# Kernel tuning notes

Hardware: AMD Instinct MI355X
Metric: run time of the kernel (lower is better)

Reference implementation:

```python
"""Hybrid decoder layer (DEPTH post-norm DeepNorm layers), parallel head groups.

Per layer (x: (BATCH, SEQ, D_MODEL) float32, positions: (BATCH, SEQ) int32):
  x <- LN1(alpha*x + 0.5*SwiGLU_1(x))                      macaron half-step FFN
  x <- LN2(alpha*x + W_out[Retention(x) || DiffAttn(x)])    parallel head groups
  x <- LN3(alpha*x + 0.5*SwiGLU_2(x))                      macaron half-step FFN
One combined input projection W_in feeds both head groups; its columns are
partitioned into [ret q|k|v|gate , diff q|k|v]. Retention runs in chunkwise-
recurrent form with multi-scale per-head decay and its own xPos-style rotation;
differential attention uses rotary (theta=10000) and is evaluated causally in
128-query blocks. Output: (BATCH, SEQ, D_MODEL).
"""
import math
import jax, jax.numpy as jnp
from jax import lax
import numpy as np

D_MODEL = 1024
BATCH = 4
SEQ = 8192
DEPTH = 1

HEAD_DIM = 64
RET_HEADS = 8
RET_WIDTH = RET_HEADS * HEAD_DIM
DIFF_HEADS = 4
DIFF_VDIM = 2 * HEAD_DIM
DIFF_WIDTH = DIFF_HEADS * DIFF_VDIM
MIX_WIDTH = RET_WIDTH + DIFF_WIDTH
DIFF_QK_WIDTH = 2 * DIFF_HEADS * HEAD_DIM
IN_WIDTH = 4 * RET_WIDTH + 2 * DIFF_QK_WIDTH + DIFF_WIDTH
D_FF = 2816
CHUNK = 128
Q_BLOCK = 128
ROPE_THETA = 10000.0
RET_THETA = 10000.0
LN_EPS = 1e-5
NORM_EPS = 1e-6
DEEPNORM_ALPHA = (2.0 * DEPTH) ** 0.25
DEEPNORM_BETA = (8.0 * DEPTH) ** -0.25


F32 = jnp.float32


def layer_norm(x, w, b):
    xf = x.astype(F32)
    mu = xf.mean(-1, keepdims=True)
    var = jnp.square(xf - mu).mean(-1, keepdims=True)
    y = (xf - mu) * lax.rsqrt(var + LN_EPS) * w.astype(F32) + b.astype(F32)
    return y.astype(x.dtype)


def swiglu(x, w_gate, w_up, w_down):
    return (jax.nn.silu(x @ w_gate) * (x @ w_up)) @ w_down


def rotary(x, positions):
    d = x.shape[-1]
    inv = 1.0 / (ROPE_THETA ** (jnp.arange(0, d, 2, dtype=F32) / d))
    ang = positions.astype(F32)[..., None] * inv
    c = jnp.cos(ang)[:, :, None, :]
    s = jnp.sin(ang)[:, :, None, :]
    x1, x2 = jnp.split(x.astype(F32), 2, axis=-1)
    return jnp.concatenate([x1 * c - x2 * s, x1 * s + x2 * c], axis=-1)


def retention_rotate(x, positions):
    d = x.shape[-1]
    inv = 1.0 / (RET_THETA ** jnp.linspace(0.0, 1.0, d // 2, dtype=F32))
    ang = positions.astype(F32)[..., None] * inv
    c = jnp.cos(ang)[:, :, None, :]
    s = jnp.sin(ang)[:, :, None, :]
    xf = x.astype(F32)
    xe, xo = xf[..., 0::2], xf[..., 1::2]
    return jnp.stack([xe * c - xo * s, xo * c + xe * s], axis=-1).reshape(xf.shape)


def retention_chunkwise(q, k, v):
    B, S, H, d = q.shape
    n_chunks = S // CHUNK
    log_g = jnp.log(1.0 - 2.0 ** (-5.0 - jnp.arange(H, dtype=F32)))
    idx = jnp.arange(CHUNK, dtype=F32)
    rel = idx[:, None] - idx[None, :]
    intra_decay = jnp.where(rel >= 0, jnp.exp(log_g[:, None, None] * jnp.maximum(rel, 0.0)), 0.0)
    q_decay = jnp.exp(log_g[:, None] * (idx + 1.0))
    k_decay = jnp.exp(log_g[:, None] * (CHUNK - 1.0 - idx))
    chunk_decay = jnp.exp(log_g * CHUNK)

    def to_chunks(t):
        return t.reshape(B, n_chunks, CHUNK, H, d).transpose(1, 0, 3, 2, 4)

    def step(state, inp):
        qi, ki, vi = inp
        scores = jnp.einsum('bhid,bhjd->bhij', qi, ki) * intra_decay
        intra = jnp.einsum('bhij,bhje->bhie', scores, vi)
        cross = jnp.einsum('bhid,bhde->bhie', qi, state) * q_decay[None, :, :, None]
        new_state = state * chunk_decay[None, :, None, None] + jnp.einsum('bhjd,hj,bhje->bhde', ki, k_decay, vi)
        return new_state, intra + cross

    state0 = jnp.zeros((B, H, d, d), F32)
    _, out = lax.scan(step, state0, (to_chunks(q), to_chunks(k), to_chunks(v)))
    return out.transpose(1, 0, 3, 2, 4).reshape(B, S, H, d)


def diff_attention(q, k, v, lam):
    B, S, H2, d = q.shape
    H = H2 // 2
    n_blk = S // Q_BLOCK
    scale = d ** -0.5
    key_pos = jnp.arange(S)
    qb = q.reshape(B, n_blk, Q_BLOCK, H2, d).transpose(1, 0, 3, 2, 4)

    def block(args):
        qi, start = args
        s = jnp.einsum('bhqd,bkhd->bhqk', qi, k) * scale
        qpos = start + jnp.arange(Q_BLOCK)
        s = jnp.where(key_pos[None, :] <= qpos[:, None], s, -jnp.inf)
        p = jax.nn.softmax(s, axis=-1).reshape(B, H, 2, Q_BLOCK, S)
        a = p[:, :, 0] - lam * p[:, :, 1]
        return jnp.einsum('bhqk,bkhe->bqhe', a, v)

    out = lax.map(block, (qb, jnp.arange(n_blk) * Q_BLOCK))
    return out.transpose(1, 0, 2, 3, 4).reshape(B, S, H, 2 * d)


def head_layernorm(y, w):
    B, S, H, e = y.shape
    mu = y.mean(-1, keepdims=True)
    var = jnp.square(y - mu).mean(-1, keepdims=True)
    return ((y - mu) * lax.rsqrt(var + NORM_EPS)).reshape(B, S, H * e) * w.astype(F32)


def head_rmsnorm(y, w):
    B, S, H, e = y.shape
    yn = y * lax.rsqrt(jnp.square(y).mean(-1, keepdims=True) + NORM_EPS)
    return yn.reshape(B, S, H * e) * w.astype(F32)


def token_mixer(x, positions, w_in, ret_norm_w, lq1, lk1, lq2, lk2, diff_norm_w, w_out, lambda_init):
    B, S, _ = x.shape
    h = x @ w_in
    splits = np.cumsum([RET_WIDTH] * 4 + [DIFF_QK_WIDTH] * 2)
    rq, rk, rv, rg, dq, dk, dv = jnp.split(h, splits, axis=-1)
    rq = retention_rotate(rq.reshape(B, S, RET_HEADS, HEAD_DIM), positions)
    rk = retention_rotate(rk.reshape(B, S, RET_HEADS, HEAD_DIM), positions) * (HEAD_DIM ** -0.5)
    rv = rv.reshape(B, S, RET_HEADS, HEAD_DIM).astype(F32)
    ret = retention_chunkwise(rq, rk, rv)
    ret = jax.nn.silu(rg.astype(F32)) * head_layernorm(ret, ret_norm_w)
    dq = rotary(dq.reshape(B, S, 2 * DIFF_HEADS, HEAD_DIM), positions)
    dk = rotary(dk.reshape(B, S, 2 * DIFF_HEADS, HEAD_DIM), positions)
    dv = dv.reshape(B, S, DIFF_HEADS, DIFF_VDIM).astype(F32)
    lam = (jnp.exp(jnp.sum(lq1.astype(F32) * lk1.astype(F32)))
           - jnp.exp(jnp.sum(lq2.astype(F32) * lk2.astype(F32))) + lambda_init)
    dif = diff_attention(dq, dk, dv, lam)
    dif = head_rmsnorm(dif, diff_norm_w) * (1.0 - lambda_init)
    merged = jnp.concatenate([ret, dif], axis=-1).astype(x.dtype)
    return merged @ w_out


def setup_inputs(seed: int = 0) -> dict:
    key = jax.random.key(seed)
    ks = jax.random.split(key, 24)
    L = DEPTH

    def nrm(k, shape, scale):
        return jax.random.normal(k, shape, F32) * scale

    def gain(k, n):
        return 1.0 + 0.02 * jax.random.normal(k, (L, n), F32)

    beta = DEEPNORM_BETA
    x = jax.random.normal(ks[0], (BATCH, SEQ, D_MODEL), F32)
    positions = jnp.broadcast_to(jnp.arange(SEQ, dtype=jnp.int32), (BATCH, SEQ))
    col_scale = np.ones((IN_WIDTH,), np.float32)
    col_scale[2 * RET_WIDTH:3 * RET_WIDTH] = beta
    col_scale[4 * RET_WIDTH + 2 * DIFF_QK_WIDTH:] = beta
    w_in = nrm(ks[1], (L, D_MODEL, IN_WIDTH), D_MODEL ** -0.5) * jnp.asarray(col_scale)
    return {
        'x': x,
        'positions': positions,
        'ffn1_w_gate': nrm(ks[2], (L, D_MODEL, D_FF), beta * D_MODEL ** -0.5),
        'ffn1_w_up': nrm(ks[3], (L, D_MODEL, D_FF), beta * D_MODEL ** -0.5),
        'ffn1_w_down': nrm(ks[4], (L, D_FF, D_MODEL), beta * D_FF ** -0.5),
        'ln1_w': gain(ks[5], D_MODEL),
        'ln1_b': nrm(ks[6], (L, D_MODEL), 0.02),
        'w_in': w_in,
        'ret_norm_w': gain(ks[7], RET_WIDTH),
        'diff_lambda_q1': nrm(ks[8], (L, HEAD_DIM), 0.1),
        'diff_lambda_k1': nrm(ks[9], (L, HEAD_DIM), 0.1),
        'diff_lambda_q2': nrm(ks[10], (L, HEAD_DIM), 0.1),
        'diff_lambda_k2': nrm(ks[11], (L, HEAD_DIM), 0.1),
        'diff_norm_w': gain(ks[12], DIFF_WIDTH),
        'w_out': nrm(ks[13], (L, MIX_WIDTH, D_MODEL), beta * MIX_WIDTH ** -0.5),
        'ln2_w': gain(ks[14], D_MODEL),
        'ln2_b': nrm(ks[15], (L, D_MODEL), 0.02),
        'ffn2_w_gate': nrm(ks[16], (L, D_MODEL, D_FF), beta * D_MODEL ** -0.5),
        'ffn2_w_up': nrm(ks[17], (L, D_MODEL, D_FF), beta * D_MODEL ** -0.5),
        'ffn2_w_down': nrm(ks[18], (L, D_FF, D_MODEL), beta * D_FF ** -0.5),
        'ln3_w': gain(ks[19], D_MODEL),
        'ln3_b': nrm(ks[20], (L, D_MODEL), 0.02),
    }


def reference(x, positions, ffn1_w_gate, ffn1_w_up, ffn1_w_down, ln1_w, ln1_b,
              w_in, ret_norm_w, diff_lambda_q1, diff_lambda_k1, diff_lambda_q2, diff_lambda_k2,
              diff_norm_w, w_out, ln2_w, ln2_b, ffn2_w_gate, ffn2_w_up, ffn2_w_down, ln3_w, ln3_b):
    alpha = DEEPNORM_ALPHA
    for l in range(DEPTH):
        lambda_init = 0.8 - 0.6 * math.exp(-0.3 * l)
        x = layer_norm(alpha * x + 0.5 * swiglu(x, ffn1_w_gate[l], ffn1_w_up[l], ffn1_w_down[l]), ln1_w[l], ln1_b[l])
        mix = token_mixer(x, positions, w_in[l], ret_norm_w[l], diff_lambda_q1[l], diff_lambda_k1[l],
                          diff_lambda_q2[l], diff_lambda_k2[l], diff_norm_w[l], w_out[l], lambda_init)
        x = layer_norm(alpha * x + mix, ln2_w[l], ln2_b[l])
        x = layer_norm(alpha * x + 0.5 * swiglu(x, ffn2_w_gate[l], ffn2_w_up[l], ffn2_w_down[l]), ln3_w[l], ln3_b[l])
    return x
```

## Files before the change

### kernel.hip

```cpp
#include <hip/hip_runtime.h>
#include <cstdio>
#include <cstdint>
namespace pg8 {
#define PG8_LAS __attribute__((address_space(3)))
typedef unsigned short bf16_t;
typedef short bf16x8 __attribute__((ext_vector_type(8)));
typedef float f32x4 __attribute__((ext_vector_type(4)));
typedef unsigned u32x4 __attribute__((ext_vector_type(4)));
constexpr int BM = 256, BK = 64, HALF = 128, HTB = HALF * BK * 2  , STAGE_BYTES = 8 * HTB, NXCD = 8, WGM = 8;

__host__ __device__ __forceinline__ int lds_byte(int r, int c) { const int st = (r >> 4) * 2 + (c >> 5), rr = r & 15, cc = c & 31, ob = rr * 64 + cc * 2; return st * 1024 + (ob ^ (((ob >> 9) & 1) << 5)); }
__host__ __device__ __forceinline__ void stage_rc(int b, int& R, int& C) { const int st = b / 1024, sb = b % 1024, swz = sb ^ (((sb >> 9) & 1) << 5); R = (st >> 1) * 16 + swz / 64; C = (st & 1) * 32 + (swz % 64) / 2; }
__host__ __device__ __forceinline__ int perm32(int rho) { const int n = rho >> 4, i = rho & 15; return 8 * (i >> 2) + 4 * n + (i & 3); }

struct Unit { int pm, pn; };
struct Gemm { const bf16_t* A; const bf16_t* Bt; int M, N, K; };

struct StaticOrder {
    int nM, nN, nwg, G, c;
    __host__ __device__ void init(int M, int N, int G_, int c_) { nM = M / BM; nN = N / BM; nwg = nM * nN; G = G_; c = c_; }
    __host__ __device__ bool next(int i, Unit& u) const {
        const long L = (long)i * G + c; if (L >= nwg) return false;
        int wgid = (int)L; { const int q = nwg / NXCD, r = nwg % NXCD, xcd = wgid % NXCD, off = wgid / NXCD; wgid = (xcd < r ? xcd * (q + 1) : r * (q + 1) + (xcd - r) * q) + off; }
        const int nig = WGM * nN, gid = wgid / nig, fm = gid * WGM, gsz = (nM - fm) < WGM ? (nM - fm) : WGM;
        u.pm = fm + ((wgid % nig) % gsz); u.pn = (wgid % nig) / gsz; return true;
    }
    __device__ __forceinline__ void a_ready(const Unit&) const {}
    __device__ __forceinline__ void done(const Unit&) const {}
};

__device__ __forceinline__ unsigned cvt_pk_bf16(float lo, float hi) { unsigned r; asm volatile("v_cvt_pk_bf16_f32 %0, %1, %2" : "=v"(r) : "v"(lo), "v"(hi)); return r; }
typedef float f32x2 __attribute__((ext_vector_type(2)));
__device__ __forceinline__ f32x2 gelu_pk(f32x2 v) {
    const f32x2 av = __builtin_elementwise_abs(v), d = av * 0.2316418882f + 1.0f;
    f32x2 t; t.x = __builtin_amdgcn_rcpf(d.x); t.y = __builtin_amdgcn_rcpf(d.y);
    f32x2 q = t * 0.5307027145f + (-0.7265760135f); q = q * t + 0.7107068705f; q = q * t + (-0.142248368f); q = q * t + 0.127414796f; q = q * t;
    const f32x2 s = (v * v) * (-0.72134752044f);
    f32x2 e; e.x = __builtin_amdgcn_exp2f(s.x); e.y = __builtin_amdgcn_exp2f(s.y);
    const f32x2 m = v * (q * e), r = v - m;
    f32x2 o; o.x = v.x < 0.f ? m.x : r.x; o.y = v.y < 0.f ? m.y : r.y; return o;
}

struct EpiSwiGLU {
    static constexpr bool PERM = true, AFTER_DRAIN = false;
    bf16_t* O; int ldc;
    __device__ __forceinline__ void operator()(const f32x4 (&acc)[2][2][4][2], const Unit& u, int wr, int wc, int fr, int fq) const {
        const int row0 = u.pm * BM + wr * 64 + fr, col0 = u.pn * HALF + wc * 32 + 8 * fq;
#pragma unroll
        for (int ai = 0; ai < 2; ++ai)
#pragma unroll
            for (int m = 0; m < 4; ++m) { bf16_t* rowp = O + (size_t)(row0 + ai * HALF + m * 16) * ldc + col0;
                f32x4 h[2];
#pragma unroll
                for (int n = 0; n < 2; ++n) { const f32x4 g = acc[ai][0][m][n], up = acc[ai][1][m][n];
#pragma unroll
                    for (int e = 0; e < 4; ++e) { const float ex = __builtin_amdgcn_exp2f(g[e] * -1.4426950408889634f); h[n][e] = g[e] * up[e] * __builtin_amdgcn_rcpf(1.0f + ex); } }
                u32x4 w; w.x = cvt_pk_bf16(h[0][0], h[0][1]); w.y = cvt_pk_bf16(h[0][2], h[0][3]); w.z = cvt_pk_bf16(h[1][0], h[1][1]); w.w = cvt_pk_bf16(h[1][2], h[1][3]);
                *(u32x4*)rowp = w; }
    }
};
struct EpiRes {
    static constexpr bool PERM = true, AFTER_DRAIN = false;
    const float* base; float* out; float alpha, scale;
    __device__ __forceinline__ void operator()(const f32x4 (&acc)[2][2][4][2], const Unit& u, int wr, int wc, int fr, int fq) const {
        const int row0 = u.pm * BM + wr * 64 + fr, col0 = u.pn * BM + wc * 32 + 8 * fq;
#pragma unroll
        for (int ai = 0; ai < 2; ++ai)
#pragma unroll
            for (int m = 0; m < 4; ++m) { const size_t off = (size_t)(row0 + ai * HALF + m * 16) * 1024 + col0;
#pragma unroll
                for (int bj = 0; bj < 2; ++bj) { const f32x4 b0 = *(const f32x4*)(base + off + bj * HALF), b1 = *(const f32x4*)(base + off + bj * HALF + 4);
                    *(f32x4*)(out + off + bj * HALF) = b0 * alpha + acc[ai][bj][m][0] * scale; *(f32x4*)(out + off + bj * HALF + 4) = b1 * alpha + acc[ai][bj][m][1] * scale; } }
    }
};
struct EpiWin {
    static constexpr bool PERM = true, AFTER_DRAIN = false;
    bf16_t* O; const float* tab; float c2;
    __device__ __forceinline__ void operator()(const f32x4 (&acc)[2][2][4][2], const Unit& u, int wr, int wc, int fr, int fq) const {
        const int row0 = u.pm * BM + wr * 64 + fr, colt = u.pn * BM, sec = colt >> 9, col0 = colt + wc * 32 + 8 * fq;
        const bool rot = (sec == 0 || sec == 1 || sec == 4 || sec == 5);
        const int fbase = (sec >= 4 ? 32 : 0) + 16 * (wc & 1) + 4 * fq;
        const float sc = (sec == 1) ? 0.125f : (sec == 4 ? c2 : 1.0f);
        bf16_t* obase = (sec < 4) ? O : O + (size_t)32768 * 2048 + (size_t)(sec - 4) * 32768 * 512 - (size_t)sec * 512; const int ldo = (sec < 4) ? 2048 : 512;
#pragma unroll
        for (int ai = 0; ai < 2; ++ai)
#pragma unroll
            for (int m = 0; m < 4; ++m) { const int row = row0 + ai * HALF + m * 16;
                f32x4 cs0 = (f32x4){1.f, 0.f, 1.f, 0.f}, cs1 = cs0;
                if (rot) { const f32x4* tp = (const f32x4*)(tab + ((size_t)row * 64 + fbase) * 2); cs0 = tp[0]; cs1 = tp[1]; }
                bf16_t* rowp = obase + (size_t)row * ldo + col0;
#pragma unroll
                for (int bj = 0; bj < 2; ++bj) { const f32x4 v0 = acc[ai][bj][m][0], v1 = acc[ai][bj][m][1];
                    const float a0 = v0[0] * cs0[0] - v0[1] * cs0[1], a1 = v0[1] * cs0[0] + v0[0] * cs0[1];
                    const float a2 = v0[2] * cs0[2] - v0[3] * cs0[3], a3 = v0[3] * cs0[2] + v0[2] * cs0[3];
                    const float a4 = v1[0] * cs1[0] - v1[1] * cs1[1], a5 = v1[1] * cs1[0] + v1[0] * cs1[1];
                    const float a6 = v1[2] * cs1[2] - v1[3] * cs1[3], a7 = v1[3] * cs1[2] + v1[2] * cs1[3];
                    u32x4 w; w.x = cvt_pk_bf16(a0 * sc, a1 * sc); w.y = cvt_pk_bf16(a2 * sc, a3 * sc); w.z = cvt_pk_bf16(a4 * sc, a5 * sc); w.w = cvt_pk_bf16(a6 * sc, a7 * sc);
                    *(u32x4*)(rowp + bj * HALF) = w; } }
    }
};

template <class Epi, class Sched, bool ALIGN_EPI = false, bool SP2 = false>
__device__ __forceinline__ void gemm_phase(PG8_LAS unsigned char* lds, const Gemm g, const Sched& S, const Epi& E) {
    const int tid = threadIdx.x, wid = __builtin_amdgcn_readfirstlane(tid >> 6), lane = tid & 63, wr = wid >> 2, wc = wid & 3, fr = lane & 15, fq = lane >> 4;
    const int K = g.K, nt = K / BK;
    unsigned voffA[2], voffB[2];
// ... 251 lines not shown
    VRD(0); SBAR(); float sacc=(P0[0]+P0[1]); \
    GAPA(C0=__builtin_amdgcn_mfma_f32_32x32x16_bf16(kf[0],qr[0],negm,0,0,0), P0[2],P0[3],P0[4],P0[5],     pw0[0]=PKW(P0,0), pw0[1]=PKW(P0,2), pw0); \
    VRD(4); SBAR(); GAPA(C1=__builtin_amdgcn_mfma_f32_32x32x16_bf16(kf[1],qr[0],negm,0,0,0), P0[6],P0[7],P0[8],P0[9],     pw0[2]=PKW(P0,4), pw0[3]=PKW(P0,6), pw0); \
    VRD(1); SBAR(); GAPA(C0=__builtin_amdgcn_mfma_f32_32x32x16_bf16(kf[2],qr[1],C0,0,0,0),   P0[10],P0[11],P0[12],P0[13], pw1[0]=PKW(P0,8), pw1[1]=PKW(P0,10), pw1); \
    VRD(5); SBAR(); GAPA(C1=__builtin_amdgcn_mfma_f32_32x32x16_bf16(kf[3],qr[1],C1,0,0,0),   P0[14],P0[15],P1[0],P1[1],   pw1[2]=PKW(P0,12),pw1[3]=PKW(P0,14), pw1); \
    VRD(2); SBAR(); GAPA(C0=__builtin_amdgcn_mfma_f32_32x32x16_bf16(kf[4],qr[2],C0,0,0,0),   P1[2],P1[3],P1[4],P1[5],     pw2[0]=PKW(P1,0), pw2[1]=PKW(P1,2), pw2); \
    VRD(6); SBAR(); GAPA(C1=__builtin_amdgcn_mfma_f32_32x32x16_bf16(kf[5],qr[2],C1,0,0,0),   P1[6],P1[7],P1[8],P1[9],     pw2[2]=PKW(P1,4), pw2[3]=PKW(P1,6), pw2); \
    VRD(3); SBAR(); GAPA(C0=__builtin_amdgcn_mfma_f32_32x32x16_bf16(kf[6],qr[3],C0,0,0,0),   P1[10],P1[11],P1[12],P1[13], pw3[0]=PKW(P1,8), pw3[1]=PKW(P1,10), pw3); \
    VRD(7); SBAR(); GAPA(C1=__builtin_amdgcn_mfma_f32_32x32x16_bf16(kf[7],qr[3],C1,0,0,0),   P1[14],P1[15],0.f,0.f,       pw3[2]=PKW(P1,12),pw3[3]=PKW(P1,14), pw3); \
    l_reg+=sacc; \
    if(GK){DMA_K((t)+3,sl_cur);} if(GV){DMA_V((t)+1,sl_next);} \
    CMASK(C0,C1,t); \
    { float a=MX3(C0[0],C0[1],C1[0]),b=MX3(C0[2],C0[3],C1[1]); a=MX3(a,C1[2],C1[3]); \
      _Pragma("unroll") for(int r=4;r<16;r+=4){a=MX3(a,C0[r],C0[r+1]);b=MX3(b,C0[r+2],C0[r+3]);a=MX3(a,C1[r],C1[r+1]);b=MX3(b,C1[r+2],C1[r+3]);} \
      float rm=__builtin_fmaxf(a,b); { auto rr=__builtin_amdgcn_permlane32_swap(__float_as_uint(rm),__float_as_uint(rm),false,false); rm=__builtin_fmaxf(__uint_as_float(rr[0]),__uint_as_float(rr[1])); } \
      resc=false; \
      if(__builtin_expect(__any(rm>(float)THRL),0)){ const float dl=__builtin_fmaxf(rm,0.f); mhat+=dl; \
        _Pragma("unroll") for(int r=0;r<16;++r){C0[r]-=dl;C1[r]-=dl;} \
        _Pragma("unroll") for(int r=0;r<16;++r)negm[r]=-mhat; asm volatile("":"+v"(negm)); \
        const float f=__builtin_amdgcn_exp2f(-dl); l_reg*=f; if(hi==0)wsf[r32]=f; resc=true; } } \
    SBAR(); \
    GAPB(o[0]=__builtin_amdgcn_mfma_f32_32x32x16_bf16(PAF(0),VFR(0),o[0],0,0,0), C0,0); \
    GAPB(o[1]=__builtin_amdgcn_mfma_f32_32x32x16_bf16(PAF(0),VFR(4),o[1],0,0,0), C0,4); \
    KRD(GL,0); GAPB(o[0]=__builtin_amdgcn_mfma_f32_32x32x16_bf16(PAF(1),VFR(1),o[0],0,0,0), C0,8); \
    KRD(GL,1); GAPB(o[1]=__builtin_amdgcn_mfma_f32_32x32x16_bf16(PAF(1),VFR(5),o[1],0,0,0), C0,12); \
    KRD(GL,2); GAPB(o[0]=__builtin_amdgcn_mfma_f32_32x32x16_bf16(PAF(2),VFR(2),o[0],0,0,0), C1,0); \
    KRD(GL,3); GAPB(o[1]=__builtin_amdgcn_mfma_f32_32x32x16_bf16(PAF(2),VFR(6),o[1],0,0,0), C1,4); \
    GAPB(o[0]=__builtin_amdgcn_mfma_f32_32x32x16_bf16(PAF(3),VFR(3),o[0],0,0,0), C1,8); \
    GAPB(o[1]=__builtin_amdgcn_mfma_f32_32x32x16_bf16(PAF(3),VFR(7),o[1],0,0,0), C1,12); \
    }while(0)
  int t=1;
  #undef CMASK
  #define CMASK(P0,P1,t) do{}while(0)
  for(;t+5<NT;t+=2){
    STEP(pB0,pB1,pA0,pA1,t,true,true,true);     WAIT_BAR(2); RESC(); ROT();
    STEP(pA0,pA1,pB0,pB1,t+1,true,true,true);   WAIT_BAR(2); RESC(); ROT();
  }
  #undef CMASK
  #define CMASK(P0,P1,t) do{int jb_=(t)-(NT-4); if(jb_>=0)cmask(P0,P1,jb_,qrel,hi);}while(0)
  #define ENDW(tt) do{ if((tt)+3<NT){WAIT_BAR(2);} else if((tt)+2<NT){WAIT_BAR(1);} else {WAIT_BAR(0);} }while(0)
  for(;t+1<NT;t+=2){
    STEP(pB0,pB1,pA0,pA1,t,(t+3<NT),(t+1<NT),(t+1<NT));       ENDW(t);   RESC(); ROT();
    STEP(pA0,pA1,pB0,pB1,t+1,(t+4<NT),(t+2<NT),(t+2<NT));     ENDW(t+1); RESC(); ROT();
  }
  STEP(pB0,pB1,pA0,pA1,NT-1,false,false,false); RESC();
  { float sacc=pB0[0]+pB0[1]; _Pragma("unroll") for(int r=2;r<16;++r)sacc+=pB0[r]; _Pragma("unroll") for(int r=0;r<16;++r)sacc+=pB1[r]; l_reg+=sacc;
    pw0=(u32x4){PKW(pB0,0),PKW(pB0,2),PKW(pB0,4),PKW(pB0,6)};pw1=(u32x4){PKW(pB0,8),PKW(pB0,10),PKW(pB0,12),PKW(pB0,14)};pw2=(u32x4){PKW(pB1,0),PKW(pB1,2),PKW(pB1,4),PKW(pB1,6)};pw3=(u32x4){PKW(pB1,8),PKW(pB1,10),PKW(pB1,12),PKW(pB1,14)};
    SBAR(); pv(o,vb0+sl_cur,PAF(0),PAF(1),PAF(2),PAF(3)); }
  #undef PKW
  #undef PAF
  #undef VFR
  #undef PIN
  #undef MX3
  #undef GAPA
  #undef GAPB
  #undef EX
  #undef VRD
  #undef KRD
  #undef STEP
  #undef ENDW
  {auto rr=__builtin_amdgcn_permlane32_swap(__float_as_uint(l_reg),__float_as_uint(l_reg),false,false);l_reg=__uint_as_float(rr[0])+__uint_as_float(rr[1]);}
  if(hi==0)wsf[32+r32]=l_reg;asm volatile("s_waitcnt lgkmcnt(0)":::"memory");
  float rli[16];
  #pragma unroll
  for(int r=0;r<16;++r)rli[r]=__builtin_amdgcn_rcpf(wsf[32+crow(r,hi)]);
  bf16*Ow=O+(rowbase+q0+wid*QBLK)*DM;
  { bf16*stg=(bf16*)(shm+LDS_OST)+wid*2048;
    #pragma unroll
    for(int r=0;r<16;++r){const int orow=crow(r,hi);
      #pragma unroll
      for(int d0=0;d0<2;++d0)stg[orow*64+d0*32+r32]=__float2bfloat16(o[d0][r]*rli[r]);}
    asm volatile("s_waitcnt lgkmcnt(0)":::"memory");
    #pragma unroll
    for(int i=0;i<4;++i){const int row=i*8+(lane>>3),ch=lane&7; const u32x4 v=*(const u32x4*)(stg+row*64+ch*8); ATTN_STORE16(Ow+(long)row*DM+ch*8,v);} }
  asm volatile("s_waitcnt lgkmcnt(0)\n\ts_barrier":::"memory");
  #undef DMA_K
  #undef DMA_V
  #undef CMASK
  #undef START
  #undef RESC
  #undef ROT
}
constexpr int ATTN_LDS_BYTES=LDS_BYTES;
struct AttnUnit { int bh; int qb; };
struct StaticOrder {
  int vcu;
  __device__ __forceinline__ explicit StaticOrder(int grid,int block):vcu((grid%8==0)?((block%8)*(grid/8)+block/8):block){}
  __device__ __forceinline__ bool next(int i,AttnUnit&u)const{ if(i>=8)return false; const int s=vcu&3; u.bh=vcu>>2; u.qb=(i&1)?(8*(i>>1)+7-s):(8*(i>>1)+s); return true; }
};
template<int THRL=8> __device__ __forceinline__ void attn_phase(char*lds,const bf16*QKV,bf16*O,int grid,int block){
  const StaticOrder S(grid,block); AttnUnit u;
  for(int i=0;S.next(i,u);++i){ const int b=u.bh>>4,vh=u.bh&15,qh=vh>>1,c=vh&1,h=vh>>2;
    attn_unit<THRL>(b,0,u.qb,QKV+qh*64,QKV+(size_t)32768*512+qh*64,QKV+(size_t)2*32768*512+h*128+c*64,O+vh*64,lds); }
}
#undef SBAR
#undef WAIT_BAR
}
#include <hip/hip_cooperative_groups.h>
namespace cg = cooperative_groups;
#define LAS __attribute__((address_space(3)))
#define GAS __attribute__((address_space(1)))
typedef unsigned short bf16;
typedef unsigned v4u __attribute__((ext_vector_type(4)));
typedef unsigned v2u __attribute__((ext_vector_type(2)));
typedef float f32x4 __attribute__((ext_vector_type(4)));
typedef float f32x2 __attribute__((ext_vector_type(2)));
typedef short bf16x8 __attribute__((ext_vector_type(8)));

constexpr int NWAVES = 8;
constexpr int BATCH = 4, SEQ = 8192, D = 1024, FF = 2816, NIN = 3584, M = BATCH * SEQ;
constexpr float LN_EPS = 1e-5f, NORM_EPS = 1e-6f;
constexpr float ALPHA = 1.189207115002721f;
constexpr float LAMBDA_INIT = 0.2f;
constexpr size_t MiB = 1u << 20;
constexpr size_t WS_W1GU = 1 * MiB, WS_W1D = 12 * MiB, WS_WIN = 18 * MiB, WS_WOUT = 25 * MiB, WS_W2GU = 27 * MiB, WS_W2D = 38 * MiB;
constexpr size_t WS_XB = 44 * MiB;
constexpr size_t WS_X1 = 108 * MiB;
constexpr size_t WS_RA = 236 * MiB;
constexpr size_t WS_TAB = 460 * MiB;
constexpr size_t WS_END = 476 * MiB;
constexpr size_t OUT_O = 0, OUT_KV = 64 * MiB;
constexpr int LDS_BYTES = 147456;

__device__ __forceinline__ unsigned f2bf(float f) { unsigned u = __builtin_bit_cast(unsigned, f); return (u + 0x7fffu + ((u >> 16) & 1u)) >> 16; }
__device__ __forceinline__ unsigned pk2(float lo, float hi) { return f2bf(lo) | (f2bf(hi) << 16); }
__device__ __forceinline__ float bflo(unsigned w) { return __builtin_bit_cast(float, w << 16); }
__device__ __forceinline__ float bfhi(unsigned w) { return __builtin_bit_cast(float, w & 0xffff0000u); }
__device__ __forceinline__ float wave_sum(float v) {
#pragma unroll
    for (int o = 1; o < 64; o <<= 1) v += __shfl_xor(v, o);
    return v;
}
#define LDS_WAIT() asm volatile("s_waitcnt lgkmcnt(0)" ::: "memory")

template <int MODE> __device__ __forceinline__ void transpose_item(const float* W, int K, int N, bf16* WT, LAS float* scr, int item, int lane) {
    const int nblk = N / 32, kb = item / nblk, nb = item % nblk, k0 = 64 * kb, n0 = 32 * nb;
#pragma unroll 8
    for (int i = 0; i < 32; ++i) { const int kk = 2 * i + (lane >> 5); scr[kk * 33 + (lane & 31)] = W[(size_t)(k0 + kk) * N + n0 + (lane & 31)]; }
    LDS_WAIT(); asm volatile("" ::: "memory");
    const int c = lane & 7;
#pragma unroll
    for (int j = 0; j < 4; ++j) { const int n = (lane >> 3) + 8 * j; const LAS float* s = scr + (8 * c) * 33 + n;
        v4u o; o.x = pk2(s[0 * 33], s[1 * 33]); o.y = pk2(s[2 * 33], s[3 * 33]); o.z = pk2(s[4 * 33], s[5 * 33]); o.w = pk2(s[6 * 33], s[7 * 33]);
        int row;
        if (MODE == 0) row = n0 + n;
        else if (MODE == 1) row = (n0 >> 7) * 256 + (n0 & 127) + n;
        else if (MODE == 2) row = (n0 >> 7) * 256 + 128 + (n0 & 127) + n;
        else { if (n0 >= 2048 && n0 < 3072) row = (n0 & ~63) + 2 * n + ((n0 >> 5) & 1); else row = n0 + n; }
        *(GAS v4u*)(WT + (size_t)row * K + k0 + 8 * c) = o; }
    LDS_WAIT(); asm volatile("" ::: "memory");
}

__device__ __forceinline__ void ln_row(const float* yrow, const float* w, const float* b, float* of, bf16* ob, int lane) {
    const GAS f32x4* yr = (const GAS f32x4*)yrow + lane;
    f32x4 v[4]; float s = 0.f;
#pragma unroll
    for (int j = 0; j < 4; ++j) { v[j] = yr[64 * j]; s += (v[j].x + v[j].y) + (v[j].z + v[j].w); }
    const float mean = wave_sum(s) * (1.f / D); float s2 = 0.f;
#pragma unroll
    for (int j = 0; j < 4; ++j) { v[j] = v[j] - mean; s2 += (v[j].x * v[j].x + v[j].y * v[j].y) + (v[j].z * v[j].z + v[j].w * v[j].w); }
    const float rstd = 1.f / sqrtf(wave_sum(s2) * (1.f / D) + LN_EPS);
#pragma unroll
    for (int j = 0; j < 4; ++j) { const f32x4 wv = ((const GAS f32x4*)w)[lane + 64 * j], bv = ((const GAS f32x4*)b)[lane + 64 * j];
        const f32x4 o = v[j] * rstd * wv + bv;
        ((GAS f32x4*)of)[lane + 64 * j] = o;
        if (ob) { v2u p; p.x = pk2(o.x, o.y); p.y = pk2(o.z, o.w); ((GAS v2u*)ob)[lane + 64 * j] = p; } }
}

namespace ret {
constexpr int QP = 72, VP = 136, PQ = 2048;
constexpr int L_Q = 0, L_K = 18432, L_VT = 36864, L_ST = 54272, L_P = 63488;
__device__ __forceinline__ float log2g(int h) { return log2f(1.0f - exp2f(-5.0f - (float)h)); }
#define RFRAG(base, row, pitch, col) (*(const LAS bf16x8*)((base) + ((row) * (pitch) + (col)) * 2))

__device__ __forceinline__ void r1_unit(LAS unsigned char* lds, const bf16* QKV, float* KV, int unit, int tid) {
    const int lane = tid & 63, w = __builtin_amdgcn_readfirstlane(tid >> 6), fr = lane & 15, fq = lane >> 4;
    const int bh = unit >> 6, ch = unit & 63, b = bh >> 3, h = bh & 7;
    const size_t rowbase = (size_t)b * SEQ + (size_t)ch * 128;
    const bf16* Kg = QKV + rowbase * PQ + 512 + h * 64; const bf16* Vg = QKV + rowbase * PQ + 1024 + h * 64;
    const float l2g = log2g(h);
    LAS bf16* Kt = (LAS bf16*)(lds + L_Q); LAS bf16* Vt = (LAS bf16*)(lds + L_VT);
#pragma unroll
    for (int it = 0; it < 2; ++it) { const int p = tid + 512 * it, j = p >> 3, c8 = p & 7;
// ... 33 lines not shown
      const f32x4 s0 = *(const GAS f32x4*)sp, s1 = *(const GAS f32x4*)(sp + 4);
      v4u o; o.x = pk2(s0.x, s0.y); o.y = pk2(s0.z, s0.w); o.z = pk2(s1.x, s1.y); o.w = pk2(s1.z, s1.w);
      *(LAS v4u*)(St + e * QP + d0) = o; }
    __syncthreads();
    bf16x8 qa[2];
#pragma unroll
    for (int kb = 0; kb < 2; ++kb) qa[kb] = RFRAG(lds + L_Q, 16 * w + fr, QP, kb * 32 + 8 * fq);
    for (int jb = 0; jb <= (w | 1); ++jb) {
        f32x4 s = (f32x4){0.f, 0.f, 0.f, 0.f};
        if (jb <= w) {
#pragma unroll
            for (int kb = 0; kb < 2; ++kb) s = __builtin_amdgcn_mfma_f32_16x16x32_bf16(qa[kb], RFRAG(lds + L_K, 16 * jb + fr, QP, kb * 32 + 8 * fq), s, 0, 0, 0);
        }
#pragma unroll
        for (int r = 0; r < 4; ++r) { const int i = 16 * w + 4 * fq + r, j = 16 * jb + fr, dd = i - j;
            const float val = (dd >= 0) ? s[r] * exp2f(l2g * (float)dd) : 0.f;
            P[i * VP + j] = (bf16)f2bf(val); }
    }
    __syncthreads();
    float y[4][4];
    const int nkb = (w >> 1) + 1;
#pragma unroll
    for (int eb = 0; eb < 4; ++eb) {
        f32x4 ai = (f32x4){0.f, 0.f, 0.f, 0.f}, ac = ai;
        for (int kb = 0; kb < nkb; ++kb) ai = __builtin_amdgcn_mfma_f32_16x16x32_bf16(RFRAG(lds + L_P, 16 * w + fr, VP, kb * 32 + 8 * fq), RFRAG(lds + L_VT, 16 * eb + fr, VP, kb * 32 + 8 * fq), ai, 0, 0, 0);
#pragma unroll
        for (int kb = 0; kb < 2; ++kb) ac = __builtin_amdgcn_mfma_f32_16x16x32_bf16(qa[kb], RFRAG(lds + L_ST, 16 * eb + fr, QP, kb * 32 + 8 * fq), ac, 0, 0, 0);
#pragma unroll
        for (int r = 0; r < 4; ++r) { const float qd = exp2f(l2g * (float)(16 * w + 4 * fq + r + 1)); y[eb][r] = ai[r] + qd * ac[r]; }
    }
#pragma unroll
    for (int r = 0; r < 4; ++r) {
        float s = (y[0][r] + y[1][r]) + (y[2][r] + y[3][r]);
        s += __shfl_xor(s, 1); s += __shfl_xor(s, 2); s += __shfl_xor(s, 4); s += __shfl_xor(s, 8);
        const float mu = s * (1.f / 64.f); float q = 0.f;
#pragma unroll
        for (int eb = 0; eb < 4; ++eb) { y[eb][r] -= mu; q += y[eb][r] * y[eb][r]; }
        q += __shfl_xor(q, 1); q += __shfl_xor(q, 2); q += __shfl_xor(q, 4); q += __shfl_xor(q, 8);
        const float rs = 1.f / sqrtf(q * (1.f / 64.f) + NORM_EPS);
#pragma unroll
        for (int eb = 0; eb < 4; ++eb) y[eb][r] *= rs;
    }
    __syncthreads();
    LAS float* Y = (LAS float*)(lds + L_P);
#pragma unroll
    for (int eb = 0; eb < 4; ++eb)
#pragma unroll
        for (int r = 0; r < 4; ++r) Y[(16 * w + 4 * fq + r) * 68 + 16 * eb + fr] = y[eb][r];
    __syncthreads();
    { const int row = tid >> 2, c0 = (tid & 3) * 16; const LAS float* yp = Y + row * 68 + c0;
      const bf16* gp = Gg + (size_t)row * PQ + c0; const float* wp = normw + h * 64 + c0;
      bf16* op = merged + (rowbase + row) * 1024 + h * 64 + c0;
#pragma unroll
      for (int half = 0; half < 2; ++half) {
          const v4u gv = *(const GAS v4u*)(gp + 8 * half); v4u o;
#pragma unroll
          for (int k = 0; k < 4; ++k) { const float g0 = bflo(gv[k]), g1 = bfhi(gv[k]);
              const float sg0 = g0 / (1.f + __expf(-g0)), sg1 = g1 / (1.f + __expf(-g1));
              const int c = 8 * half + 2 * k;
              o[k] = pk2(yp[c] * wp[c] * sg0, yp[c + 1] * wp[c + 1] * sg1); }
          *(GAS v4u*)(op + 8 * half) = o; } }
    __syncthreads();
}
#undef RFRAG
}

struct Args { const float* in[22]; const int* pos; float* out; unsigned char* ws; int ph_lo, ph_hi; };
enum { I_X = 0, I_POS = 1, I_F1G = 2, I_F1U = 3, I_F1D = 4, I_LN1W = 5, I_LN1B = 6, I_WIN = 7, I_RNW = 8, I_LQ1 = 9, I_LK1 = 10, I_LQ2 = 11, I_LK2 = 12, I_DNW = 13, I_WOUT = 14,
       I_LN2W = 15, I_LN2B = 16, I_F2G = 17, I_F2U = 18, I_F2D = 19, I_LN3W = 20, I_LN3B = 21 };
constexpr int N_PHASES = 13;

__global__ void __launch_bounds__(NWAVES * 64, 2) mega_fwd(Args args) {
    extern __shared__ __attribute__((aligned(16))) unsigned char lds_raw[];
    LAS unsigned char* lds = (LAS unsigned char*)lds_raw;
    const int tid = threadIdx.x, lane = tid & 63, wave = __builtin_amdgcn_readfirstlane(tid >> 6);
    const int G = gridDim.x; const int bx = blockIdx.x; const int vcu = (G % 8 == 0) ? (bx % 8) * (G / 8) + bx / 8 : bx;
    const int gw = vcu * NWAVES + wave, NGW = G * NWAVES;
    unsigned char* ws = args.ws;
    bf16* W1GU = (bf16*)(ws + WS_W1GU); bf16* W1D = (bf16*)(ws + WS_W1D); bf16* WIN = (bf16*)(ws + WS_WIN); bf16* WOUT = (bf16*)(ws + WS_WOUT); bf16* W2GU = (bf16*)(ws + WS_W2GU); bf16* W2D = (bf16*)(ws + WS_W2D);
    bf16* XB = (bf16*)(ws + WS_XB); float* X1 = (float*)(ws + WS_X1); bf16* RA = (bf16*)(ws + WS_RA); float* TAB = (float*)(ws + WS_TAB);
    float* Y = args.out; bf16* OB = (bf16*)((unsigned char*)args.out + OUT_O); float* KV = (float*)((unsigned char*)args.out + OUT_KV);
    const int lo = args.ph_lo, hi = args.ph_hi;
    cg::grid_group grid = cg::this_grid();
#ifndef PHASE_MASK
#define PHASE_MASK 0xffff
#endif
#define IN(k) (((PHASE_MASK >> (k)) & 1) && lo <= (k) && (k) < hi)
#define SEAM(k) do { if (IN(k) && IN((k) + 1)) grid.sync(); } while (0)

    if (IN(0)) {
        LAS float* scr = (LAS float*)(lds + wave * 16384);
        constexpr int I_GU = (D / 64) * (FF / 32), I_DN = (FF / 64) * (D / 32), I_IN = (D / 64) * (NIN / 32), I_OUT = (D / 64) * (D / 32);
        constexpr int NITEMS = 4 * I_GU + 2 * I_DN + I_IN + I_OUT;
        for (int it = gw; it < NITEMS; it += NGW) {
            int r = it;
            if (r < I_GU) { transpose_item<1>(args.in[I_F1G], D, FF, W1GU, scr, r, lane); continue; } r -= I_GU;
            if (r < I_GU) { transpose_item<2>(args.in[I_F1U], D, FF, W1GU, scr, r, lane); continue; } r -= I_GU;
            if (r < I_DN) { transpose_item<0>(args.in[I_F1D], FF, D, W1D, scr, r, lane); continue; } r -= I_DN;
            if (r < I_IN) { transpose_item<3>(args.in[I_WIN], D, NIN, WIN, scr, r, lane); continue; } r -= I_IN;
            if (r < I_OUT) { transpose_item<0>(args.in[I_WOUT], D, D, WOUT, scr, r, lane); continue; } r -= I_OUT;
            if (r < I_GU) { transpose_item<1>(args.in[I_F2G], D, FF, W2GU, scr, r, lane); continue; } r -= I_GU;
            if (r < I_GU) { transpose_item<2>(args.in[I_F2U], D, FF, W2GU, scr, r, lane); continue; } r -= I_GU;
            transpose_item<0>(args.in[I_F2D], FF, D, W2D, scr, r, lane);
        }
        const float* x = args.in[I_X];
        for (int m = gw; m < M; m += NGW) { const GAS f32x4* xr = (const GAS f32x4*)(x + (size_t)m * D) + lane; GAS v2u* o = (GAS v2u*)(XB + (size_t)m * D) + lane;
#pragma unroll
            for (int j = 0; j < 4; ++j) { const f32x4 v = xr[64 * j]; v2u p; p.x = pk2(v.x, v.y); p.y = pk2(v.z, v.w); o[64 * j] = p; } }
        for (int m = gw; m < M; m += NGW) {
            const float pos = (float)args.pos[m];
            const float inv = (lane < 32) ? exp2f(-13.287712379549449f * ((float)lane * (1.0f / 31.0f))) : exp2f(-13.287712379549449f * ((float)(lane - 32) * (1.0f / 32.0f)));
            const float ang = pos * inv;
            const double rev = (double)ang * 0.15915494309189535; const float fr = (float)(rev - __builtin_rint(rev));
            f32x2 cs; cs.x = __builtin_amdgcn_cosf(fr); cs.y = __builtin_amdgcn_sinf(fr);
            ((GAS f32x2*)TAB)[(size_t)m * 64 + lane] = cs; }
    }
    SEAM(0);
    if (IN(1)) { pg8::Gemm g{XB, W1GU, M, 2 * FF, D}; pg8::StaticOrder S; S.init(M, 2 * FF, G, bx); pg8::EpiSwiGLU E{RA, FF};
        pg8::gemm_phase<pg8::EpiSwiGLU, pg8::StaticOrder, true, true>(lds, g, S, E); }
    SEAM(1);
    if (IN(2)) { pg8::Gemm g{RA, W1D, M, D, FF}; pg8::StaticOrder S; S.init(M, D, G, bx); pg8::EpiRes E{args.in[I_X], Y, ALPHA, 0.5f};
        pg8::gemm_phase<pg8::EpiRes, pg8::StaticOrder, true, true>(lds, g, S, E); }
    SEAM(2);
    if (IN(3)) { for (int m = gw; m < M; m += NGW) ln_row(Y + (size_t)m * D, args.in[I_LN1W], args.in[I_LN1B], X1 + (size_t)m * D, XB + (size_t)m * D, lane); }
    SEAM(3);
    if (IN(4)) { pg8::Gemm g{XB, WIN, M, NIN, D}; pg8::StaticOrder S; S.init(M, NIN, G, bx); pg8::EpiWin E{RA, TAB, attn_body::C2};
        pg8::gemm_phase<pg8::EpiWin, pg8::StaticOrder, true, true>(lds, g, S, E); }
    SEAM(4);
    if (IN(5)) {
        for (int u = vcu; u < 2048; u += G) ret::r1_unit(lds, RA, KV, u, tid);
        attn_body::attn_phase<8>((char*)lds_raw, (const attn_body::bf16*)(RA + (size_t)M * 2048), (attn_body::bf16*)OB, G, bx);
    }
    SEAM(5);
    if (IN(6)) {
        for (int e = vcu * 512 + tid; e < 32 * 4096; e += G * 512) { const int bh = e >> 12, idx = e & 4095; const float cd = exp2f(ret::log2g(bh & 7) * 128.f);
            float* p = KV + (size_t)bh * 64 * 4096 + idx; float s = 0.f;
            for (int i0 = 0; i0 < 64; i0 += 16) { float t[16];
#pragma unroll
                for (int i = 0; i < 16; ++i) t[i] = p[(size_t)(i0 + i) * 4096];
#pragma unroll
                for (int i = 0; i < 16; ++i) { p[(size_t)(i0 + i) * 4096] = s; s = cd * s + t[i]; } } }
    }
    SEAM(6);
    if (IN(7)) {
        for (int u = vcu; u < 2048; u += G) ret::r3_unit(lds, RA, KV, args.in[I_RNW], XB, u, tid);
        float lam; { const float p1 = args.in[I_LQ1][lane] * args.in[I_LK1][lane], p2 = args.in[I_LQ2][lane] * args.in[I_LK2][lane]; lam = __expf(wave_sum(p1)) - __expf(wave_sum(p2)) + LAMBDA_INIT; }
        const int hh = lane >> 4, e0 = (lane & 15) * 8; const float* dw = args.in[I_DNW] + hh * 128 + e0;
        for (int m = gw; m < M; m += NGW) { const bf16* orow = OB + (size_t)m * D + hh * 256 + e0;
            const v4u o1 = *(const GAS v4u*)orow, o2 = *(const GAS v4u*)(orow + 128); float a[8]; float q = 0.f;
#pragma unroll
            for (int k = 0; k < 4; ++k) { a[2 * k] = bflo(o1[k]) - lam * bflo(o2[k]); a[2 * k + 1] = bfhi(o1[k]) - lam * bfhi(o2[k]); q += a[2 * k] * a[2 * k] + a[2 * k + 1] * a[2 * k + 1]; }
            q += __shfl_xor(q, 1); q += __shfl_xor(q, 2); q += __shfl_xor(q, 4); q += __shfl_xor(q, 8);
            const float rs = (1.0f - LAMBDA_INIT) / sqrtf(q * (1.f / 128.f) + NORM_EPS); v4u o;
#pragma unroll
            for (int k = 0; k < 4; ++k) o[k] = pk2(a[2 * k] * rs * dw[2 * k], a[2 * k + 1] * rs * dw[2 * k + 1]);
            *(GAS v4u*)(XB + (size_t)m * D + 512 + hh * 128 + e0) = o; }
    }
    SEAM(7);
    if (IN(8)) { pg8::Gemm g{XB, WOUT, M, D, D}; pg8::StaticOrder S; S.init(M, D, G, bx); pg8::EpiRes E{X1, Y, ALPHA, 1.0f};
        pg8::gemm_phase<pg8::EpiRes, pg8::StaticOrder, true, true>(lds, g, S, E); }
    SEAM(8);
    if (IN(9)) { for (int m = gw; m < M; m += NGW) ln_row(Y + (size_t)m * D, args.in[I_LN2W], args.in[I_LN2B], X1 + (size_t)m * D, XB + (size_t)m * D, lane); }
    SEAM(9);
    if (IN(10)) { pg8::Gemm g{XB, W2GU, M, 2 * FF, D}; pg8::StaticOrder S; S.init(M, 2 * FF, G, bx); pg8::EpiSwiGLU E{RA, FF};
        pg8::gemm_phase<pg8::EpiSwiGLU, pg8::StaticOrder, true, true>(lds, g, S, E); }
    SEAM(10);
    if (IN(11)) { pg8::Gemm g{RA, W2D, M, D, FF}; pg8::StaticOrder S; S.init(M, D, G, bx); pg8::EpiRes E{X1, Y, ALPHA, 0.5f};
        pg8::gemm_phase<pg8::EpiRes, pg8::StaticOrder, true, true>(lds, g, S, E); }
    SEAM(11);
    if (IN(12)) { for (int m = gw; m < M; m += NGW) ln_row(Y + (size_t)m * D, args.in[I_LN3W], args.in[I_LN3B], Y + (size_t)m * D, nullptr, lane); }
#undef IN
#undef SEAM
}

#ifndef MK_N_LAUNCHES
#define MK_N_LAUNCHES 1
#endif
extern "C" void kernel_launch(void* const* d_in, const int* in_sizes, int n_in, void* d_out, int out_size, void* d_ws, size_t ws_size, hipStream_t stream) {
    static int grid = 0;
    if (grid == 0) {
        if (n_in != 22 || in_sizes[0] != M * D || out_size != M * D || ws_size < WS_END) { fprintf(stderr, "kernel_launch: unexpected shapes (n_in %d, in0 %d, out %d, ws %zu); nothing launched\n", n_in, n_in > 0 ? in_sizes[0] : -1, out_size, ws_size); grid = -1; return; }
        int dev = 0, cus = 0, per_cu = 0;
        if (hipGetDevice(&dev) != hipSuccess || hipDeviceGetAttribute(&cus, hipDeviceAttributeMultiprocessorCount, dev) != hipSuccess) { grid = -1; return; }
        if (hipFuncSetAttribute((const void*)mega_fwd, hipFuncAttributeMaxDynamicSharedMemorySize, LDS_BYTES) != hipSuccess) { fprintf(stderr, "kernel_launch: hipFuncSetAttribute failed\n"); grid = -1; return; }
        if (hipOccupancyMaxActiveBlocksPerMultiprocessor(&per_cu, (const void*)mega_fwd, NWAVES * 64, LDS_BYTES) != hipSuccess || per_cu < 1) { fprintf(stderr, "kernel_launch: occupancy query says %d\n", per_cu); per_cu = 1; }
        (void)hipGetLastError();
        grid = cus * 1;
    }
    if (grid < 0) return;
    Args a{};
    for (int i = 0; i < 22; ++i) a.in[i] = (const float*)d_in[i];
    a.pos = (const int*)d_in[1]; a.out = (float*)d_out; a.ws = (unsigned char*)d_ws;
#if MK_N_LAUNCHES == 1
    a.ph_lo = 0; a.ph_hi = N_PHASES;
    void* kargs[] = {&a};
    hipError_t e = hipLaunchCooperativeKernel((const void*)mega_fwd, dim3(grid), dim3(NWAVES * 64), kargs, LDS_BYTES, stream);
    if (e != hipSuccess) fprintf(stderr, "cooperative launch failed: %s (grid %d)\n", hipGetErrorString(e), grid);
#else
    for (int p = 0; p < N_PHASES; ++p) { a.ph_lo = p; a.ph_hi = p + 1; hipLaunchKernelGGL(mega_fwd, dim3(grid), dim3(NWAVES * 64), LDS_BYTES, stream, a); }
#endif
}
```

Baseline: 2.623 ms.

## Replace cooperative grid syncs with hierarchical per-XCD atomic barrier

Measured after the change: 2.378 ms. 9.4% less time.

```diff
diff --git a/kernel.hip b/kernel.hip
--- a/kernel.hip
+++ b/kernel.hip
@@ -17,11 +17,11 @@
 struct Gemm { const bf16_t* A; const bf16_t* Bt; int M, N, K; };
 
 struct StaticOrder {
-    int nM, nN, nwg, G, c;
+    int nM, nN, nwg, G, c, rep = 1;
     __host__ __device__ void init(int M, int N, int G_, int c_) { nM = M / BM; nN = N / BM; nwg = nM * nN; G = G_; c = c_; }
     __host__ __device__ bool next(int i, Unit& u) const {
-        const long L = (long)i * G + c; if (L >= nwg) return false;
-        int wgid = (int)L; { const int q = nwg / NXCD, r = nwg % NXCD, xcd = wgid % NXCD, off = wgid / NXCD; wgid = (xcd < r ? xcd * (q + 1) : r * (q + 1) + (xcd - r) * q) + off; }
+        const long L = (long)i * G + c; if (L >= (long)nwg * rep) return false;
+        int wgid = (int)(L % nwg); { const int q = nwg / NXCD, r = nwg % NXCD, xcd = wgid % NXCD, off = wgid / NXCD; wgid = (xcd < r ? xcd * (q + 1) : r * (q + 1) + (xcd - r) * q) + off; }
         const int nig = WGM * nN, gid = wgid / nig, fm = gid * WGM, gsz = (nM - fm) < WGM ? (nM - fm) : WGM;
         u.pm = fm + ((wgid % nig) % gsz); u.pn = (wgid % nig) / gsz; return true;
     }
@@ -439,11 +439,14 @@
   #undef ROT
 }
 constexpr int ATTN_LDS_BYTES=LDS_BYTES;
+#ifndef ATT_REP
+#define ATT_REP 1
+#endif
 struct AttnUnit { int bh; int qb; };
 struct StaticOrder {
   int vcu;
   __device__ __forceinline__ explicit StaticOrder(int grid,int block):vcu((grid%8==0)?((block%8)*(grid/8)+block/8):block){}
-  __device__ __forceinline__ bool next(int i,AttnUnit&u)const{ if(i>=8)return false; const int s=vcu&3; u.bh=vcu>>2; u.qb=(i&1)?(8*(i>>1)+7-s):(8*(i>>1)+s); return true; }
+  __device__ __forceinline__ bool next(int i,AttnUnit&u)const{ if(i>=8*ATT_REP)return false; const int s=vcu&3,ii=i&7; u.bh=vcu>>2; u.qb=(ii&1)?(8*(ii>>1)+7-s):(8*(ii>>1)+s); return true; }
 };
 template<int THRL=8> __device__ __forceinline__ void attn_phase(char*lds,const bf16*QKV,bf16*O,int grid,int block){
   const StaticOrder S(grid,block); AttnUnit u;
@@ -453,9 +456,81 @@
 #undef SBAR
 #undef WAIT_BAR
 }
+#ifndef LAS
+#define LAS __attribute__((address_space(3)))
+#endif
+#define XB_TMO      128
+#define XB_XCNT(j)  (256  + 64 * (j))
+#define XB_XSUB(j)  (1280 + 64 * (j))
+#define XB_XGEN(j)  (2304 + 64 * (j))
+#define XB_TOP      3328
+#define XB_TOPGEN   3392
+#define XCD_BAR_WORDS 3456
+#define XB_SPIN_CAP (1u << 18)
+
+__device__ __forceinline__ unsigned xb_ld(unsigned* p)              { return __hip_atomic_load(p, __ATOMIC_RELAXED, __HIP_MEMORY_SCOPE_AGENT); }
+__device__ __forceinline__ unsigned xb_add(unsigned* p, unsigned v) { return __hip_atomic_fetch_add(p, v, __ATOMIC_RELAXED, __HIP_MEMORY_SCOPE_AGENT); }
+__device__ __forceinline__ unsigned xb_xcc_id() { return (unsigned)__builtin_amdgcn_s_getreg((3 << 11) | 20) & 0xFu; }
+#define XB_SPIN(cond, bar) do { unsigned _sp = 0; while (cond) { __builtin_amdgcn_s_sleep(1); \
+    if ((++_sp & 255u) == 0u) { if (xb_ld(&(bar)[XB_TMO])) break; if (_sp > XB_SPIN_CAP) { atomicAdd(&(bar)[XB_TMO], 1u); break; } } } } while (0)
+
+struct XcdBarrier {
+    unsigned* bar; unsigned x;
+    volatile LAS unsigned* st;
+};
+
+__device__ __forceinline__ XcdBarrier xcd_barrier_post(unsigned* bar, volatile LAS unsigned* st) {
+    XcdBarrier b; b.bar = bar; b.x = xb_xcc_id(); b.st = st;
+    if (threadIdx.x == 0) (void)xb_add(&bar[XB_XCNT(b.x)], 1u);
+    return b;
+}
+__device__ __forceinline__ void xcd_barrier_complete(unsigned* bar, unsigned x, unsigned& nloc, unsigned& nx) {
+    const unsigned G = gridDim.x * gridDim.y * gridDim.z;
+    unsigned sum, cnt, mine, sp = 0u;
+    for (;;) {
+        sum = 0u; cnt = 0u; mine = 0u;
+#pragma unroll
+        for (unsigned j = 0; j < 16; ++j) { const unsigned c = xb_ld(&bar[XB_XCNT(j)]); sum += c; cnt += (c > 0u) ? 1u : 0u; mine = (j == x) ? c : mine; }
+        if (sum == G) break;
+        __builtin_amdgcn_s_sleep(1);
+        if ((++sp & 255u) == 0u) { if (xb_ld(&bar[XB_TMO])) break; if (sp > XB_SPIN_CAP) { atomicAdd(&bar[XB_TMO], 1u); break; } }
+    }
+    nloc = mine > 0u ? mine : 1u; nx = cnt > 0u ? cnt : 1u;
+}
+
+__device__ __forceinline__ void xcd_barrier(const XcdBarrier& b) {
+    asm volatile("s_waitcnt vmcnt(0)" ::: "memory");
+    __syncthreads();
+    if (threadIdx.x == 0) {
+        unsigned* bar = b.bar;
+        __builtin_amdgcn_s_waitcnt(0);
+        unsigned nloc = b.st[0], nx = b.st[1];
+        if (nloc == 0u) { xcd_barrier_complete(bar, b.x, nloc, nx); b.st[0] = nloc; b.st[1] = nx; }
+        const unsigned old = xb_add(&bar[XB_XSUB(b.x)], 1u);
+        const unsigned gen = old / nloc;
+        if (old + 1u == (gen + 1u) * nloc) {
+            __builtin_amdgcn_fence(__ATOMIC_RELEASE, "agent");
+            asm volatile("s_waitcnt vmcnt(0)" ::: "memory");
+            const unsigned og = xb_add(&bar[XB_TOP], 1u);
+            const unsigned tg = og / nx;
+            if (og + 1u == (tg + 1u) * nx) xb_add(&bar[XB_TOPGEN], 1u);
+            else XB_SPIN(xb_ld(&bar[XB_TOPGEN]) == tg, bar);
+            __builtin_amdgcn_fence(__ATOMIC_ACQUIRE, "agent");
+            xb_add(&bar[XB_XGEN(b.x)], 1u);
+            asm volatile("s_waitcnt vmcnt(0)" ::: "memory");
+        } else {
+            XB_SPIN(xb_ld(&bar[XB_XGEN(b.x)]) == gen, bar);
+            __builtin_amdgcn_fence(__ATOMIC_ACQUIRE, "agent");
+            asm volatile("s_waitcnt vmcnt(0)" ::: "memory");
+        }
+    }
+    __syncthreads();
+}
 #include <hip/hip_cooperative_groups.h>
 namespace cg = cooperative_groups;
+#ifndef LAS
 #define LAS __attribute__((address_space(3)))
+#endif
 #define GAS __attribute__((address_space(1)))
 typedef unsigned short bf16;
 typedef unsigned v4u __attribute__((ext_vector_type(4)));
@@ -655,13 +730,39 @@
     float* Y = args.out; bf16* OB = (bf16*)((unsigned char*)args.out + OUT_O); float* KV = (float*)((unsigned char*)args.out + OUT_KV);
     const int lo = args.ph_lo, hi = args.ph_hi;
     cg::grid_group grid = cg::this_grid();
+    volatile LAS unsigned* xst = (volatile LAS unsigned*)(lds + 131072 + 256);
+    if (tid < 64) ((LAS unsigned*)(lds + 131072))[tid + 64] = 0u;
+    __syncthreads();
+    XcdBarrier xbar = xcd_barrier_post((unsigned*)ws, xst);
 #ifndef PHASE_MASK
 #define PHASE_MASK 0xffff
 #endif
 #define IN(k) (((PHASE_MASK >> (k)) & 1) && lo <= (k) && (k) < hi)
-#define SEAM(k) do { if (IN(k) && IN((k) + 1)) grid.sync(); } while (0)
-
-    if (IN(0)) {
+#ifndef CG_SEAMS
+#define CG_SEAMS 0x1
+#endif
+#define SEAM(k) do { if (IN(k) && IN((k) + 1)) { if ((CG_SEAMS >> (k)) & 1) grid.sync(); else xcd_barrier(xbar); } } while (0)
+#ifndef R1_REP
+#define R1_REP 1
+#endif
+#ifndef R3_REP
+#define R3_REP 1
+#endif
+#ifndef G1_REP
+#define G1_REP 1
+#endif
+#ifndef G2_REP
+#define G2_REP 1
+#endif
+#ifndef G4_REP
+#define G4_REP 1
+#endif
+#ifndef DUP_MASK
+#define DUP_MASK 0
+#endif
+#define REP(k) for (int rep_ = 0; rep_ <= ((DUP_MASK >> (k)) & 1); ++rep_, ((rep_ <= ((DUP_MASK >> (k)) & 1)) ? grid.sync() : (void)0))
+
+    if (IN(0)) REP(0) {
         LAS float* scr = (LAS float*)(lds + wave * 16384);
         constexpr int I_GU = (D / 64) * (FF / 32), I_DN = (FF / 64) * (D / 32), I_IN = (D / 64) * (NIN / 32), I_OUT = (D / 64) * (D / 32);
         constexpr int NITEMS = 4 * I_GU + 2 * I_DN + I_IN + I_OUT;
@@ -689,23 +790,23 @@
             ((GAS f32x2*)TAB)[(size_t)m * 64 + lane] = cs; }
     }
     SEAM(0);
-    if (IN(1)) { pg8::Gemm g{XB, W1GU, M, 2 * FF, D}; pg8::StaticOrder S; S.init(M, 2 * FF, G, bx); pg8::EpiSwiGLU E{RA, FF};
+    if (IN(1)) REP(1) { pg8::Gemm g{XB, W1GU, M, 2 * FF, D}; pg8::StaticOrder S; S.init(M, 2 * FF, G, bx); S.rep = G1_REP; pg8::EpiSwiGLU E{RA, FF};
         pg8::gemm_phase<pg8::EpiSwiGLU, pg8::StaticOrder, true, true>(lds, g, S, E); }
     SEAM(1);
-    if (IN(2)) { pg8::Gemm g{RA, W1D, M, D, FF}; pg8::StaticOrder S; S.init(M, D, G, bx); pg8::EpiRes E{args.in[I_X], Y, ALPHA, 0.5f};
+    if (IN(2)) REP(2) { pg8::Gemm g{RA, W1D, M, D, FF}; pg8::StaticOrder S; S.init(M, D, G, bx); S.rep = G2_REP; pg8::EpiRes E{args.in[I_X], Y, ALPHA, 0.5f};
         pg8::gemm_phase<pg8::EpiRes, pg8::StaticOrder, true, true>(lds, g, S, E); }
     SEAM(2);
-    if (IN(3)) { for (int m = gw; m < M; m += NGW) ln_row(Y + (size_t)m * D, args.in[I_LN1W], args.in[I_LN1B], X1 + (size_t)m * D, XB + (size_t)m * D, lane); }
+    if (IN(3)) REP(3) { for (int m = gw; m < M; m += NGW) ln_row(Y + (size_t)m * D, args.in[I_LN1W], args.in[I_LN1B], X1 + (size_t)m * D, XB + (size_t)m * D, lane); }
     SEAM(3);
-    if (IN(4)) { pg8::Gemm g{XB, WIN, M, NIN, D}; pg8::StaticOrder S; S.init(M, NIN, G, bx); pg8::EpiWin E{RA, TAB, attn_body::C2};
+    if (IN(4)) REP(4) { pg8::Gemm g{XB, WIN, M, NIN, D}; pg8::StaticOrder S; S.init(M, NIN, G, bx); S.rep = G4_REP; pg8::EpiWin E{RA, TAB, attn_body::C2};
         pg8::gemm_phase<pg8::EpiWin, pg8::StaticOrder, true, true>(lds, g, S, E); }
     SEAM(4);
-    if (IN(5)) {
-        for (int u = vcu; u < 2048; u += G) ret::r1_unit(lds, RA, KV, u, tid);
+    if (IN(5)) REP(5) {
+        for (int rr = 0; rr < R1_REP; ++rr) for (int u = vcu; u < 2048; u += G) ret::r1_unit(lds, RA, KV, u, tid);
         attn_body::attn_phase<8>((char*)lds_raw, (const attn_body::bf16*)(RA + (size_t)M * 2048), (attn_body::bf16*)OB, G, bx);
     }
     SEAM(5);
-    if (IN(6)) {
+    if (IN(6)) REP(6) {
         for (int e = vcu * 512 + tid; e < 32 * 4096; e += G * 512) { const int bh = e >> 12, idx = e & 4095; const float cd = exp2f(ret::log2g(bh & 7) * 128.f);
             float* p = KV + (size_t)bh * 64 * 4096 + idx; float s = 0.f;
             for (int i0 = 0; i0 < 64; i0 += 16) { float t[16];
@@ -715,8 +816,8 @@
                 for (int i = 0; i < 16; ++i) { p[(size_t)(i0 + i) * 4096] = s; s = cd * s + t[i]; } } }
     }
     SEAM(6);
-    if (IN(7)) {
-        for (int u = vcu; u < 2048; u += G) ret::r3_unit(lds, RA, KV, args.in[I_RNW], XB, u, tid);
+    if (IN(7)) REP(7) {
+        for (int rr = 0; rr < R3_REP; ++rr) for (int u = vcu; u < 2048; u += G) ret::r3_unit(lds, RA, KV, args.in[I_RNW], XB, u, tid);
         float lam; { const float p1 = args.in[I_LQ1][lane] * args.in[I_LK1][lane], p2 = args.in[I_LQ2][lane] * args.in[I_LK2][lane]; lam = __expf(wave_sum(p1)) - __expf(wave_sum(p2)) + LAMBDA_INIT; }
         const int hh = lane >> 4, e0 = (lane & 15) * 8; const float* dw = args.in[I_DNW] + hh * 128 + e0;
         for (int m = gw; m < M; m += NGW) { const bf16* orow = OB + (size_t)m * D + hh * 256 + e0;
@@ -730,18 +831,18 @@
             *(GAS v4u*)(XB + (size_t)m * D + 512 + hh * 128 + e0) = o; }
     }
     SEAM(7);
-    if (IN(8)) { pg8::Gemm g{XB, WOUT, M, D, D}; pg8::StaticOrder S; S.init(M, D, G, bx); pg8::EpiRes E{X1, Y, ALPHA, 1.0f};
+    if (IN(8)) REP(8) { pg8::Gemm g{XB, WOUT, M, D, D}; pg8::StaticOrder S; S.init(M, D, G, bx); pg8::EpiRes E{X1, Y, ALPHA, 1.0f};
         pg8::gemm_phase<pg8::EpiRes, pg8::StaticOrder, true, true>(lds, g, S, E); }
     SEAM(8);
-    if (IN(9)) { for (int m = gw; m < M; m += NGW) ln_row(Y + (size_t)m * D, args.in[I_LN2W], args.in[I_LN2B], X1 + (size_t)m * D, XB + (size_t)m * D, lane); }
+    if (IN(9)) REP(9) { for (int m = gw; m < M; m += NGW) ln_row(Y + (size_t)m * D, args.in[I_LN2W], args.in[I_LN2B], X1 + (size_t)m * D, XB + (size_t)m * D, lane); }
     SEAM(9);
-    if (IN(10)) { pg8::Gemm g{XB, W2GU, M, 2 * FF, D}; pg8::StaticOrder S; S.init(M, 2 * FF, G, bx); pg8::EpiSwiGLU E{RA, FF};
+    if (IN(10)) REP(10) { pg8::Gemm g{XB, W2GU, M, 2 * FF, D}; pg8::StaticOrder S; S.init(M, 2 * FF, G, bx); pg8::EpiSwiGLU E{RA, FF};
         pg8::gemm_phase<pg8::EpiSwiGLU, pg8::StaticOrder, true, true>(lds, g, S, E); }
     SEAM(10);
-    if (IN(11)) { pg8::Gemm g{RA, W2D, M, D, FF}; pg8::StaticOrder S; S.init(M, D, G, bx); pg8::EpiRes E{X1, Y, ALPHA, 0.5f};
+    if (IN(11)) REP(11) { pg8::Gemm g{RA, W2D, M, D, FF}; pg8::StaticOrder S; S.init(M, D, G, bx); pg8::EpiRes E{X1, Y, ALPHA, 0.5f};
         pg8::gemm_phase<pg8::EpiRes, pg8::StaticOrder, true, true>(lds, g, S, E); }
     SEAM(11);
-    if (IN(12)) { for (int m = gw; m < M; m += NGW) ln_row(Y + (size_t)m * D, args.in[I_LN3W], args.in[I_LN3B], Y + (size_t)m * D, nullptr, lane); }
+    if (IN(12)) REP(12) { for (int m = gw; m < M; m += NGW) ln_row(Y + (size_t)m * D, args.in[I_LN3W], args.in[I_LN3B], Y + (size_t)m * D, nullptr, lane); }
 #undef IN
 #undef SEAM
 }
@@ -761,6 +862,7 @@
         grid = cus * 1;
     }
     if (grid < 0) return;
+    if (hipMemsetAsync(d_ws, 0, 16384, stream) != hipSuccess) { fprintf(stderr, "kernel_launch: memset failed\n"); return; }
     Args a{};
     for (int i = 0; i < 22; ++i) a.in[i] = (const float*)d_in[i];
     a.pos = (const int*)d_in[1]; a.out = (float*)d_out; a.ws = (unsigned char*)d_ws;
```
